# Optimization experiments

Measured on AMD Instinct MI355X. Metric: run time of the kernel, lower is better.

## Reference

```python
"""Hybrid decoder block: adaLN-conditioned macaron SwiGLU FFNs around a parallel, gate-merged pair of token mixers (chunkwise multi-scale retention and differential attention with ALiBi), followed by a final RMSNorm.

Inputs:  x (BATCH, SEQ, D_MODEL) float32, c (BATCH, D_MODEL) float32 conditioning vector, plus per-layer parameters stacked on a leading DEPTH axis.
Output:  (BATCH, SEQ, D_MODEL).
"""
import math
import jax, jax.numpy as jnp
from jax import lax

D_MODEL = 1024
BATCH = 8
SEQ = 2048
DEPTH = 1

RET_HEADS = 4
RET_QK_DIM = D_MODEL // RET_HEADS
RET_V_DIM = 2 * RET_QK_DIM
RET_CHUNK = 128
DIFF_HEAD_DIM = 64
DIFF_HEADS = D_MODEL // (2 * DIFF_HEAD_DIM)
DIFF_V_DIM = 2 * DIFF_HEAD_DIM
Q_BLOCK = 128
D_FF = 2816
N_BRANCH = 2
N_SUB = 3
N_MOD = 3
EPS = 1e-6

RET_QK_W = RET_HEADS * RET_QK_DIM
RET_V_W = RET_HEADS * RET_V_DIM
DIFF_QK_W = DIFF_HEADS * 2 * DIFF_HEAD_DIM
DIFF_V_W = DIFF_HEADS * DIFF_V_DIM
GATE_W = N_BRANCH * D_MODEL
IN_W = 2 * RET_QK_W + 2 * RET_V_W + 2 * DIFF_QK_W + DIFF_V_W + GATE_W
SPLIT_POINTS = (
    RET_QK_W,
    2 * RET_QK_W,
    2 * RET_QK_W + RET_V_W,
    2 * RET_QK_W + 2 * RET_V_W,
    2 * RET_QK_W + 2 * RET_V_W + DIFF_QK_W,
    2 * RET_QK_W + 2 * RET_V_W + 2 * DIFF_QK_W,
    2 * RET_QK_W + 2 * RET_V_W + 2 * DIFF_QK_W + DIFF_V_W,
)


def lambda_init(layer_idx):
    return 0.8 - 0.6 * math.exp(-0.3 * layer_idx)


def rmsnorm(x, g):
    xf = x.astype(jnp.float32)
    y = xf * lax.rsqrt(jnp.mean(xf * xf, axis=-1, keepdims=True) + EPS)
    return (y * g.astype(jnp.float32)).astype(x.dtype)


def modulate(x, g, shift, scale):
    return rmsnorm(x, g) * (1 + scale[:, None, :]) + shift[:, None, :]


def swiglu(h, w_in, w_out):
    a, b = jnp.split(h @ w_in, 2, axis=-1)
    return (jax.nn.silu(a) * b) @ w_out


def retention_chunkwise(q, k, v):
    """Causal multi-scale retention, chunkwise-recurrent form.
    q, k: (B, S, H, dk); v: (B, S, H, dv), float32. Returns (B, S, H, dv)."""
    B, S, H, dk = q.shape
    dv = v.shape[-1]
    C = RET_CHUNK
    N = S // C
    log_g = jnp.log1p(-jnp.exp2(-5.0 - jnp.arange(H, dtype=jnp.float32)))
    pos = jnp.arange(C, dtype=jnp.float32)
    rel = pos[:, None] - pos[None, :]
    decay_intra = jnp.where(rel[None] >= 0,
                            jnp.exp(jnp.maximum(rel, 0.0)[None] * log_g[:, None, None]),
                            0.0)
    xi = jnp.exp((pos + 1.0)[None, :] * log_g[:, None])[..., None]
    zeta = jnp.exp((C - 1.0 - pos)[None, :] * log_g[:, None])[..., None]
    g_chunk = jnp.exp(C * log_g)[:, None, None]

    def to_chunks(t):
        return t.reshape(B, N, C, H, t.shape[-1]).transpose(1, 0, 3, 2, 4)

    def step(R, inp):
        qc, kc, vc = inp
        intra = jnp.einsum('bhcd,bhsd->bhcs', qc, kc) * decay_intra
        o = (jnp.einsum('bhcs,bhse->bhce', intra, vc)
             + jnp.einsum('bhcd,bhde->bhce', qc, R) * xi)
        R = R * g_chunk + jnp.einsum('bhsd,bhse->bhde', kc * zeta, vc)
        return R, o

    R0 = jnp.zeros((B, H, dk, dv), jnp.float32)
    _, o = lax.scan(step, R0, (to_chunks(q), to_chunks(k), to_chunks(v)))
    return o.transpose(1, 0, 3, 2, 4).reshape(B, S, H, dv)


def diff_attention(q, k, v, lam):
    """Causal differential attention with ALiBi, swept over 128-query blocks.
    q, k: (B, H, 2, S, dh) float32; v: (B, H, S, dv) float32. Returns (B, S, H, dv)."""
    B, H, _, S, dh = q.shape
    dv = v.shape[-1]
    nb = S // Q_BLOCK
    scale = dh ** -0.5
    slopes = jnp.exp2(-8.0 * (jnp.arange(H, dtype=jnp.float32) + 1.0) / H)
    kpos = jnp.arange(S)

    def block(i):
        start = i * Q_BLOCK
        qb = lax.dynamic_slice_in_dim(q, start, Q_BLOCK, axis=3)
        qpos = start + jnp.arange(Q_BLOCK)
        dist = (qpos[:, None] - kpos[None, :]).astype(jnp.float32)
        bias = -slopes[:, None, None] * dist
        s = jnp.einsum('bhmqd,bhmkd->bhmqk', qb, k) * scale + bias[None, :, None]
        s = jnp.where(dist >= 0, s, -jnp.inf)
        p = jax.nn.softmax(s, axis=-1)
        a = p[:, :, 0] - lam * p[:, :, 1]
        return jnp.einsum('bhqk,bhkd->bhqd', a, v)

    o = lax.map(block, jnp.arange(nb))
    return o.transpose(1, 0, 3, 2, 4).reshape(B, S, H, dv)


def setup_inputs(seed: int = 0) -> dict:
    key = jax.random.key(seed)
    ks = jax.random.split(key, 18)
    L, D, F = DEPTH, D_MODEL, D_FF
    nrm = lambda k, shape, fan_in: jax.random.normal(k, shape, jnp.float32) * fan_in ** -0.5
    return {
        "x": jax.random.normal(ks[0], (BATCH, SEQ, D), jnp.float32),
        "c": jax.random.normal(ks[1], (BATCH, D), jnp.float32),
        "w_cond": nrm(ks[2], (L, D, N_SUB * N_MOD * D), D),
        "b_cond": 0.01 * jax.random.normal(ks[3], (L, N_SUB * N_MOD * D), jnp.float32),
        "g_norm": 1.0 + 0.02 * jax.random.normal(ks[4], (L, N_SUB, D), jnp.float32),
        "w_ffn1_in": nrm(ks[5], (L, D, 2 * F), D),
        "w_ffn1_out": nrm(ks[6], (L, F, D), F),
        "w_in": nrm(ks[7], (L, D, IN_W), D),
        "w_ret_out": nrm(ks[8], (L, RET_V_W, D), RET_V_W),
        "diff_lambda": 0.1 * jax.random.normal(ks[9], (L, 4, DIFF_HEAD_DIM), jnp.float32),
        "diff_subln": 1.0 + 0.02 * jax.random.normal(ks[10], (L, DIFF_V_DIM), jnp.float32),
        "w_diff_out": nrm(ks[11], (L, DIFF_V_W, D), DIFF_V_W),
        "w_out": nrm(ks[12], (L, D, D), D),
        "w_ffn2_in": nrm(ks[13], (L, D, 2 * F), D),
        "w_ffn2_out": nrm(ks[14], (L, F, D), F),
        "g_final": 1.0 + 0.02 * jax.random.normal(ks[15], (D,), jnp.float32),
    }


def reference(x, c, w_cond, b_cond, g_norm, w_ffn1_in, w_ffn1_out, w_in, w_ret_out,
              diff_lambda, diff_subln, w_diff_out, w_out, w_ffn2_in, w_ffn2_out, g_final):
    B, S, D = x.shape
    c_act = jax.nn.silu(c)
    for l in range(DEPTH):
        mod = (c_act @ w_cond[l] + b_cond[l]).reshape(B, N_SUB, N_MOD, D)

        h = modulate(x, g_norm[l, 0], mod[:, 0, 0], mod[:, 0, 1])
        x = x + 0.5 * mod[:, 0, 2][:, None, :] * swiglu(h, w_ffn1_in[l], w_ffn1_out[l])

        h = modulate(x, g_norm[l, 1], mod[:, 1, 0], mod[:, 1, 1])
        rq, rk, rv, rg, dq, dk_, dv_, gates = jnp.split(h @ w_in[l], SPLIT_POINTS, axis=-1)

        f32 = jnp.float32
        rq = rq.reshape(B, S, RET_HEADS, RET_QK_DIM).astype(f32)
        rk = rk.reshape(B, S, RET_HEADS, RET_QK_DIM).astype(f32) * RET_QK_DIM ** -0.5
        rv = rv.reshape(B, S, RET_HEADS, RET_V_DIM).astype(f32)
        ro = retention_chunkwise(rq, rk, rv)
        mu = jnp.mean(ro, axis=-1, keepdims=True)
        var = jnp.mean(jnp.square(ro - mu), axis=-1, keepdims=True)
        ro = ((ro - mu) * lax.rsqrt(var + EPS)).reshape(B, S, RET_V_W).astype(x.dtype)
        y_ret = (jax.nn.silu(rg) * ro) @ w_ret_out[l]

        lam_init = lambda_init(l)
        lp = diff_lambda[l].astype(f32)
        lam = jnp.exp(jnp.sum(lp[0] * lp[1])) - jnp.exp(jnp.sum(lp[2] * lp[3])) + lam_init
        dq = dq.reshape(B, S, DIFF_HEADS, 2, DIFF_HEAD_DIM).transpose(0, 2, 3, 1, 4).astype(f32)
        dk_ = dk_.reshape(B, S, DIFF_HEADS, 2, DIFF_HEAD_DIM).transpose(0, 2, 3, 1, 4).astype(f32)
        dv_ = dv_.reshape(B, S, DIFF_HEADS, DIFF_V_DIM).transpose(0, 2, 1, 3).astype(f32)
        do = diff_attention(dq, dk_, dv_, lam)
        do = rmsnorm(do, diff_subln[l]) * (1.0 - lam_init)
        y_diff = do.reshape(B, S, DIFF_V_W).astype(x.dtype) @ w_diff_out[l]

        gates = jax.nn.sigmoid(gates.reshape(B, S, N_BRANCH, D))
        y = gates[:, :, 0] * y_ret + gates[:, :, 1] * y_diff
        x = x + mod[:, 1, 2][:, None, :] * (y @ w_out[l])

        h = modulate(x, g_norm[l, 2], mod[:, 2, 0], mod[:, 2, 1])
        x = x + 0.5 * mod[:, 2, 2][:, None, :] * swiglu(h, w_ffn2_in[l], w_ffn2_out[l])

    return rmsnorm(x, g_final)
```

## Files before the change

### kernel.hip

```cpp
#include <hip/hip_runtime.h>
#include <hip/hip_cooperative_groups.h>
#include <cstdio>
#include <cstdint>
namespace cg = cooperative_groups;

#define LAS __attribute__((address_space(3)))
#define DI __device__ __forceinline__
typedef unsigned short bf16_t;
typedef short bf16x8 __attribute__((ext_vector_type(8)));
typedef float f32x4 __attribute__((ext_vector_type(4)));
typedef float f32x16 __attribute__((ext_vector_type(16)));
typedef unsigned u32x4 __attribute__((ext_vector_type(4)));
typedef unsigned u32x2 __attribute__((ext_vector_type(2)));
typedef short s16x4 __attribute__((ext_vector_type(4)));

constexpr int D = 1024, SEQ = 2048, NB = 8, M = NB * SEQ, FF = 2816, INW = 11264, NMOD = 9216;
constexpr int GB = 4, MG = GB * SEQ;
constexpr int C_RQ = 0, C_RK = 1024, C_RV = 2048, C_RG = 4096, C_DQ = 6144, C_DK = 7168, C_DV = 8192, C_GT = 9216;
constexpr float EPS = 1e-6f;
constexpr size_t MiB = 1u << 20;
constexpr size_t WS_CTL = 0, WS_BAR = 16384, CTL_ZERO = 65536, WS_MOD = 65536, WS_W1I = 1 * MiB, WS_W1O = 12 * MiB, WS_WIN = 18 * MiB, WS_WRO = 40 * MiB, WS_WDO = 44 * MiB, WS_WO = 46 * MiB,
                 WS_H = 48 * MiB, WS_BIG = 80 * MiB, WS_END = 256 * MiB;
constexpr int LDS_BYTES = 131072 + 256;

DI unsigned cvt_pk_bf16(float lo, float hi) { unsigned r; asm volatile("v_cvt_pk_bf16_f32 %0, %1, %2" : "=v"(r) : "v"(lo), "v"(hi)); return r; }
DI float bf_lo(unsigned w) { return __uint_as_float(w << 16); }
DI float bf_hi(unsigned w) { return __uint_as_float(w & 0xffff0000u); }
DI float sigmoidf_(float x) { return __builtin_amdgcn_rcpf(1.f + __expf(-x)); }
DI float siluf_(float x) { return x * sigmoidf_(x); }
DI unsigned char* opq(unsigned char* p) { asm volatile("" : "+s"(p)); return p; }
DI int opqi(int v) { asm volatile("" : "+s"(v)); return v; }
DI int olane() { int l = __builtin_amdgcn_mbcnt_hi(~0u, __builtin_amdgcn_mbcnt_lo(~0u, 0u)); asm volatile("" : "+v"(l)); return l; }
DI float wave_sum(float v) {
    int l = __builtin_amdgcn_mbcnt_hi(~0u, __builtin_amdgcn_mbcnt_lo(~0u, 0u)); asm volatile("" : "+v"(l));
#pragma unroll
    for (int o = 1; o < 64; o <<= 1) v += __uint_as_float(__builtin_amdgcn_ds_bpermute((l ^ o) << 2, __float_as_uint(v)));
    return v;
}
DI float xhalf_sum(float v) { auto rr = __builtin_amdgcn_permlane32_swap(__float_as_uint(v), __float_as_uint(v), false, false); return __uint_as_float(rr[0]) + __uint_as_float(rr[1]); }
DI float xhalf_max(float v) { auto rr = __builtin_amdgcn_permlane32_swap(__float_as_uint(v), __float_as_uint(v), false, false); return fmaxf(__uint_as_float(rr[0]), __uint_as_float(rr[1])); }

namespace pg8 {
constexpr int BM = 256, BK = 64, HALF = 128, HTB = HALF * BK * 2, STAGE_BYTES = 8 * HTB, NXCD = 8, WGM = 8;
__host__ __device__ __forceinline__ int lds_byte(int r, int c) { const int st = (r >> 4) * 2 + (c >> 5), rr = r & 15, cc = c & 31, ob = rr * 64 + cc * 2; return st * 1024 + (ob ^ (((ob >> 9) & 1) << 5)); }
__host__ __device__ __forceinline__ void stage_rc(int b, int& R, int& C) { const int st = b / 1024, sb = b % 1024, swz = sb ^ (((sb >> 9) & 1) << 5); R = (st >> 1) * 16 + swz / 64; C = (st & 1) * 32 + (swz % 64) / 2; }
__host__ __device__ __forceinline__ int perm32(int rho) { const int n = rho >> 4, i = rho & 15; return 8 * (i >> 2) + 4 * n + (i & 3); }

struct Unit { int pm, pn; };
struct Gemm { const bf16_t* A; const bf16_t* Bt; int M, N, K, lda, ldb; };

struct StaticOrder {
    int nM, nN, nwg, G, c;
    __host__ __device__ void init(int M_, int N_, int G_, int c_) { nM = M_ / BM; nN = N_ / BM; nwg = nM * nN; G = G_; c = c_; }
    __host__ __device__ bool next(int i, Unit& u) const {
        const long L = (long)i * G + c; if (L >= nwg) return false;
        int wgid = (int)L; { const int q = nwg / NXCD, r = nwg % NXCD, xcd = wgid % NXCD, off = wgid / NXCD; wgid = (xcd < r ? xcd * (q + 1) : r * (q + 1) + (xcd - r) * q) + off; }
        const int nig = WGM * nN, gid = wgid / nig, fm = gid * WGM, gsz = (nM - fm) < WGM ? (nM - fm) : WGM;
        u.pm = fm + ((wgid % nig) % gsz); u.pn = (wgid % nig) / gsz; return true;
    }
};


struct EpiSwiglu {
    static constexpr bool PERM = true;
    bf16_t* U; int ldc;
    DI void operator()(const f32x4 (&acc)[2][2][4][2], const Unit& u, int wr, int wc, int fr, int fq) const {
        const int row0 = u.pm * BM + wr * 64 + fr, col0 = u.pn * 128 + wc * 32 + 8 * fq;
// ... 160 lines not shown
                for (int m = 0; m < 4; ++m)
#pragma unroll
                    for (int n = 0; n < 2; ++n) acc[a][b][m][n] = (f32x4){0.f, 0.f, 0.f, 0.f};
        cur = nxt; cA = nA; cB = nB; ++ui;
        if (wr == 1) PG8_BAR;
    }
    PG8_WAIT_V(0);
    PG8_BAR;
#undef PG8_SA
#undef PG8_SB
#undef PG8_STAGE
#undef PG8_LDA
#undef PG8_LDB
#undef PG8_MMA
#undef PG8_WAIT_V
#undef PG8_WAIT_L
#undef PG8_BAR
#undef PG8_SCHED
}
}

namespace att {
typedef short v4i16_t __attribute__((ext_vector_type(4)));
DI int fsw(int row) { return ((row & 3) << 2) | ((row >> 2) & 3); }
DI s16x4 vtr(LAS const unsigned char* p) { return __builtin_bit_cast(s16x4, __builtin_amdgcn_ds_read_tr16_b64_v4i16((LAS v4i16_t*)p)); }
DI void dma16(const void* g, LAS unsigned char* l) { __builtin_amdgcn_global_load_lds((const unsigned*)g, (LAS unsigned*)l, 16, 0, 0); }
#define MFMA32(a, b, c) __builtin_amdgcn_mfma_f32_32x32x16_bf16((a), (b), (c), 0, 0, 0)
DI bf16x8 pack8(const f32x16& x, int s8) {
    u32x4 p; p.x = cvt_pk_bf16(x[s8 + 0], x[s8 + 1]); p.y = cvt_pk_bf16(x[s8 + 2], x[s8 + 3]); p.z = cvt_pk_bf16(x[s8 + 4], x[s8 + 5]); p.w = cvt_pk_bf16(x[s8 + 6], x[s8 + 7]);
    return __builtin_bit_cast(bf16x8, p);
}
#define WAITV0() asm volatile("s_waitcnt vmcnt(0)" ::: "memory")

DI void diff_unit(LAS unsigned char* lds, bf16_t* P, int b, int head, int qb, float lam, const float* subln, const int wid) {
    const int lane = olane(), r = lane & 31, h = lane >> 5;
    const int mp = wid >> 2, qg = wid & 3, q0 = 128 * qb + 32 * qg, iq = q0 + r;
    bf16_t* rowb = P + (size_t)b * SEQ * INW;
    bf16x8 qf[4];
    { const bf16_t* qp = rowb + (size_t)iq * INW + C_DQ + head * 128 + mp * 64 + 8 * h;
#pragma unroll
      for (int ks = 0; ks < 4; ++ks) qf[ks] = *(const bf16x8*)(qp + 16 * ks); }
    const int NT = 2 * (qb + 1);
    unsigned koff[2], voff[2];
#pragma unroll
    for (int i = 0; i < 2; ++i) { const int L = wid * 2 + i, row = 4 * L + (lane >> 4), p = lane & 15, ch = p ^ fsw(row);
        koff[i] = (unsigned)(row * INW + C_DK + head * 128 + ch * 8) * 2u; voff[i] = (unsigned)(row * INW + C_DV + head * 128 + ch * 8) * 2u; }
    const char* gb = (const char*)rowb;
    const float slope = __builtin_amdgcn_exp2f(-(float)(head + 1));
    const float c2 = slope * 1.4426950408889634f, c2x5 = 5.f * c2;
    const int fr_ = fsw(r);
    int kadr[4];
#pragma unroll
    for (int ks = 0; ks < 4; ++ks) kadr[ks] = 256 * r + 16 * ((8 * mp + 2 * ks + h) ^ fr_);
    const int i16 = lane & 15, q4 = i16 >> 2, p4 = i16 & 3, gg = (lane >> 4) & 1;
    int vlow[2], ebx[4];
#pragma unroll
    for (int jh = 0; jh < 2; ++jh) vlow[jh] = 256 * (8 * jh + 4 * h + q4) + 16 * ((2 * gg + (p4 >> 1)) ^ (2 * jh + h)) + 8 * (p4 & 1);
#pragma unroll
    for (int eb = 0; eb < 4; ++eb) ebx[eb] = 64 * (eb ^ q4);
    int vadr[2][4];
#pragma unroll
    for (int jh = 0; jh < 2; ++jh)
#pragma unroll
        for (int eb = 0; eb < 4; ++eb) vadr[jh][eb] = vlow[jh] + ebx[eb];
    f32x16 o[4];
#pragma unroll
    for (int eb = 0; eb < 4; ++eb) o[eb] = (f32x16){};
    float mrun = 0.f, lrun = 0.f; bool first = true;
#define DIFF_DMA(t, bi) do { const char* src_ = gb + (size_t)(t) * 64 * INW * 2; _Pragma("unroll") for (int i_ = 0; i_ < 2; ++i_) { \
        dma16(src_ + koff[i_], lds + (bi) * 32768 + (wid * 2 + i_) * 1024); dma16(src_ + voff[i_], lds + (bi) * 32768 + 16384 + (wid * 2 + i_) * 1024); } } while (0)
    DIFF_DMA(NT - 1, 0);
    for (int it = 0; it < NT; ++it) {
        const int t = NT - 1 - it;
        WAITV0(); __syncthreads();
        if (it + 1 < NT) DIFF_DMA(t - 1, (it + 1) & 1);
        if (64 * t <= q0 + 31) {
            LAS const unsigned char* Kb = lds + (it & 1) * 32768; LAS const unsigned char* Vb = Kb + 16384;
            const float base = (float)(64 * t + 4 * h - iq) * c2 - mrun;
            f32x16 st[2];
            { float bv = base;
#pragma unroll
              for (int kb = 0; kb < 2; ++kb)
#pragma unroll
                  for (int i = 0; i < 16; ++i) { st[kb][i] = bv; bv += ((i & 3) == 3) ? c2x5 : c2; } }
#pragma unroll
            for (int kb = 0; kb < 2; ++kb) {
#pragma unroll
                for (int ks = 0; ks < 4; ++ks) { const bf16x8 kf = *(const LAS bf16x8*)(Kb + kb * 8192 + kadr[ks]); st[kb] = MFMA32(kf, qf[ks], st[kb]); } }
            __builtin_amdgcn_sched_barrier(0);
            if (64 * t + 63 > q0) {
                const int lim = iq - 64 * t - 4 * h;
#pragma unroll
                for (int kb = 0; kb < 2; ++kb)
#pragma unroll
                    for (int i = 0; i < 16; ++i) if (32 * kb + (i & 3) + 8 * (i >> 2) > lim) st[kb][i] = -INFINITY;
            }
            float mx = fmaxf(st[0][0], st[1][0]);
#pragma unroll
            for (int i = 1; i < 16; ++i) mx = fmaxf(mx, fmaxf(st[0][i], st[1][i]));
            mx = xhalf_max(mx);
            if (first) {
                first = false; mrun = mx;
#pragma unroll
                for (int kb = 0; kb < 2; ++kb)
#pragma unroll
                    for (int i = 0; i < 16; ++i) st[kb][i] -= mx;
            } else if (__any(mx > 5.f)) {
                const float dl = fmaxf(mx, 0.f), alpha = __builtin_amdgcn_exp2f(-dl);
                mrun += dl; lrun *= alpha;
#pragma unroll
                for (int kb = 0; kb < 2; ++kb)
#pragma unroll
                    for (int i = 0; i < 16; ++i) st[kb][i] -= dl;
#pragma unroll
                for (int eb = 0; eb < 4; ++eb) o[eb] = o[eb] * alpha;
            }
            float ls = 0.f;
#pragma unroll
            for (int kb = 0; kb < 2; ++kb)
#pragma unroll
                for (int i = 0; i < 16; ++i) { const float p = __builtin_amdgcn_exp2f(st[kb][i]); st[kb][i] = p; ls += p; }
            lrun += ls;
            bf16x8 pf[4];
#pragma unroll
            for (int s = 0; s < 4; ++s) pf[s] = pack8(st[s >> 1], 8 * (s & 1));
            __builtin_amdgcn_sched_barrier(0);
#pragma unroll
            for (int s = 0; s < 4; ++s) {
#pragma unroll
                for (int eb = 0; eb < 4; ++eb) {
                    const s16x4 lo = vtr(Vb + vadr[0][eb] + 4096 * s), hi = vtr(Vb + vadr[1][eb] + 4096 * s);
                    const bf16x8 vf = __builtin_shufflevector(lo, hi, 0, 1, 2, 3, 4, 5, 6, 7);
                    o[eb] = MFMA32(vf, pf[s], o[eb]);
                }
                __builtin_amdgcn_sched_barrier(0);
            }
        }
    }
#undef DIFF_DMA
    { const float lt = xhalf_sum(lrun), inv = 1.f / lt;
#pragma unroll
      for (int eb = 0; eb < 4; ++eb) o[eb] = o[eb] * inv; }
    __syncthreads();
    LAS float* X = (LAS float*)(lds + qg * 16384);
    if (mp == 1) {
#pragma unroll
        for (int eb = 0; eb < 4; ++eb)
#pragma unroll
            for (int i = 0; i < 16; ++i) X[(eb * 16 + i) * 64 + lane] = o[eb][i];
    }
    __syncthreads();
    if (mp == 0) {
        float ss = 0.f;
#pragma unroll
        for (int eb = 0; eb < 4; ++eb)
#pragma unroll
            for (int i = 0; i < 16; ++i) { const float d = o[eb][i] - lam * X[(eb * 16 + i) * 64 + lane]; o[eb][i] = d; ss += d * d; }
        ss = xhalf_sum(ss);
        const float rs = __builtin_amdgcn_rsqf(ss * (1.f / 128.f) + EPS) * 0.8f;
        bf16_t* op = rowb + (size_t)iq * INW + C_DQ + head * 128 + 4 * h;
#pragma unroll
        for (int eb = 0; eb < 4; ++eb)
#pragma unroll
            for (int g4 = 0; g4 < 4; ++g4) { const int e = 32 * eb + 8 * g4; const f32x4 w = *(const f32x4*)(subln + e + 4 * h);
                u32x2 v; v.x = cvt_pk_bf16(o[eb][4 * g4 + 0] * rs * w[0], o[eb][4 * g4 + 1] * rs * w[1]); v.y = cvt_pk_bf16(o[eb][4 * g4 + 2] * rs * w[2], o[eb][4 * g4 + 3] * rs * w[3]);
                *(u32x2*)(op + e) = v; }
    }
    __syncthreads();
}

DI void ret_unit(LAS unsigned char* lds, bf16_t* P, int b, int head, int qb, const int wid) {
    const int lane = olane(), r = lane & 31, h = lane >> 5;
    const int hh = wid >> 2, qg = wid & 3, q0 = 128 * qb + 32 * qg, iq = q0 + r;
    bf16_t* rowb = P + (size_t)b * SEQ * INW;
    bf16x8 qf[8];
    { const bf16_t* qp = rowb + (size_t)iq * INW + C_RQ + head * 256 + 128 * hh + 8 * h;
#pragma unroll
      for (int ks = 0; ks < 8; ++ks) qf[ks] = *(const bf16x8*)(qp + 16 * ks); }
    const int NT = 4 * (qb + 1);
    unsigned goff[6];
#pragma unroll
    for (int i = 0; i < 6; ++i) { const int L = wid * 6 + i;
        if (L < 16) { const int row = 2 * L + (lane >> 5), pos = lane & 31, ch = (pos & 16) + ((pos & 15) ^ fsw(row)); goff[i] = (unsigned)(row * INW + C_RK + head * 256 + ch * 8) * 2u; }
        else { const int row = L - 16, ch = (lane & 48) + ((lane & 15) ^ fsw(row)); goff[i] = (unsigned)(row * INW + C_RV + head * 512 + ch * 8) * 2u; } }
    const char* gb = (const char*)rowb;
    const float lg = __builtin_amdgcn_logf(1.f - __builtin_amdgcn_exp2f(-5.f - (float)head));
    const int fr_ = fsw(r);
    const int i16 = lane & 15, q4 = i16 >> 2, p4 = i16 & 3, gg = (lane >> 4) & 1;
    int vlow[2], ebx[4];
#pragma unroll
    for (int jh = 0; jh < 2; ++jh) vlow[jh] = 1024 * (8 * jh + 4 * h + q4) + 16 * ((2 * gg + (p4 >> 1)) ^ (2 * jh + h)) + 8 * (p4 & 1) + 512 * hh;
#pragma unroll
    for (int e3 = 0; e3 < 4; ++e3) ebx[e3] = 64 * (e3 ^ q4);
    LAS float* XS = (LAS float*)(lds + 98304 + wid * 4096) + lane;
    LAS const float* XP = (LAS const float*)(lds + 98304 + (wid ^ 4) * 4096) + lane;
    f32x16 o[8];
#pragma unroll
    for (int eb = 0; eb < 8; ++eb) o[eb] = (f32x16){};
#define RET_DMA(t, bi) do { const char* src_ = gb + (size_t)(t) * 32 * INW * 2; _Pragma("unroll") for (int i_ = 0; i_ < 6; ++i_) dma16(src_ + goff[i_], lds + (bi) * 49152 + (wid * 6 + i_) * 1024); } while (0)
    RET_DMA(0, 0);
    for (int t = 0; t < NT; ++t) {
        WAITV0(); __syncthreads();
        if (t + 1 < NT) RET_DMA(t + 1, (t + 1) & 1);
        const bool live = (32 * t <= q0 + 31);
        LAS const unsigned char* Kb = lds + (t & 1) * 49152; LAS const unsigned char* Vb = Kb + 16384;
        f32x16 st = (f32x16){};
        if (live) {
#pragma unroll
            for (int ks = 0; ks < 8; ++ks) { const bf16x8 kf = *(const LAS bf16x8*)(Kb + 512 * r + 256 * hh + 16 * ((2 * ks + h) ^ fr_)); st = MFMA32(kf, qf[ks], st); }
#pragma unroll
            for (int i = 0; i < 16; ++i) XS[i * 64] = st[i];
        }
        __syncthreads();
        if (live) {
#pragma unroll
            for (int i = 0; i < 16; ++i) st[i] += XP[i * 64];
            const float rowf = __builtin_amdgcn_exp2f(lg * (float)(iq - 32 * t - 31));
#pragma unroll
            for (int i = 0; i < 16; ++i) st[i] *= rowf;
            if (32 * t + 31 > q0) {
                const int lim = iq - 32 * t - 4 * h;
#pragma unroll
                for (int i = 0; i < 16; ++i) if ((i & 3) + 8 * (i >> 2) > lim) st[i] = 0.f;
            }
            bf16x8 pf[2];
            pf[0] = pack8(st, 0); pf[1] = pack8(st, 8);
#pragma unroll
            for (int s = 0; s < 2; ++s)
#pragma unroll
                for (int eb = 0; eb < 8; ++eb) {
                    const int co = 256 * (eb >> 2) + 16384 * s;
                    const s16x4 lo = vtr(Vb + vlow[0] + ebx[eb & 3] + co), hi = vtr(Vb + vlow[1] + ebx[eb & 3] + co);
                    const bf16x8 vf = __builtin_shufflevector(lo, hi, 0, 1, 2, 3, 4, 5, 6, 7);
                    o[eb] = MFMA32(vf, pf[s], o[eb]);
                }
        }
    }
#undef RET_DMA
    float s1 = 0.f, s2 = 0.f;
#pragma unroll
    for (int eb = 0; eb < 8; ++eb)
#pragma unroll
        for (int i = 0; i < 16; ++i) { const float v = o[eb][i]; s1 += v; s2 += v * v; }
    s1 = xhalf_sum(s1); s2 = xhalf_sum(s2);
    __syncthreads();
    LAS float* ST = (LAS float*)lds;
    if (h == 0) { ST[(wid * 32 + r) * 2] = s1; ST[(wid * 32 + r) * 2 + 1] = s2; }
    __syncthreads();
    { const float t1 = s1 + ST[((wid ^ 4) * 32 + r) * 2], t2 = s2 + ST[((wid ^ 4) * 32 + r) * 2 + 1];
      const float mean = t1 * (1.f / 512.f); const float var = fmaxf(t2 * (1.f / 512.f) - mean * mean, 0.f);
      const float rstd = __builtin_amdgcn_rsqf(var + EPS);
      bf16_t* op = rowb + (size_t)iq * INW + C_RG + head * 512 + 256 * hh + 4 * h;
#pragma unroll
      for (int eb = 0; eb < 8; ++eb)
#pragma unroll
          for (int g4 = 0; g4 < 4; ++g4) { bf16_t* pp = op + 32 * eb + 8 * g4; const u32x2 gq = *(const u32x2*)pp;
              u32x2 v; v.x = cvt_pk_bf16((o[eb][4 * g4 + 0] - mean) * rstd * bf_lo(gq.x), (o[eb][4 * g4 + 1] - mean) * rstd * bf_hi(gq.x));
              v.y = cvt_pk_bf16((o[eb][4 * g4 + 2] - mean) * rstd * bf_lo(gq.y), (o[eb][4 * g4 + 3] - mean) * rstd * bf_hi(gq.y));
              *(u32x2*)pp = v; } }
    __syncthreads();
}
}

DI void tr_item(const float* W, int K, int N, bf16_t* WT, int mode, LAS float* scr, int item, int lane) {
    const int nblk = N / 32, kb = item / nblk, nb = item % nblk, k0 = 64 * kb, n0 = 32 * nb;
    int rowbase = n0;
    if (mode) { const int which = n0 / FF, j = n0 - which * FF; rowbase = 256 * (j / 128) + 128 * which + (j % 128); }
#pragma unroll 8
    for (int i = 0; i < 32; ++i) { const int kk = 2 * i + (lane >> 5); scr[kk * 33 + (lane & 31)] = W[(size_t)(k0 + kk) * N + n0 + (lane & 31)]; }
    asm volatile("s_waitcnt lgkmcnt(0)" ::: "memory");
    const int c = lane & 7;
#pragma unroll
    for (int j = 0; j < 4; ++j) { const int n = (lane >> 3) + 8 * j; const LAS float* s = scr + (8 * c) * 33 + n;
        u32x4 o; o.x = cvt_pk_bf16(s[0 * 33], s[1 * 33]); o.y = cvt_pk_bf16(s[2 * 33], s[3 * 33]); o.z = cvt_pk_bf16(s[4 * 33], s[5 * 33]); o.w = cvt_pk_bf16(s[6 * 33], s[7 * 33]);
        *(u32x4*)(WT + (size_t)(rowbase + n) * K + k0 + 8 * c) = o; }
    asm volatile("s_waitcnt lgkmcnt(0)" ::: "memory");
}
DI void modulate_rows(const float* X, const float* g, const float* modsub, bf16_t* H, int ngw, const int wid) {
    const int lane = olane(), gw = opqi(blockIdx.x * 8 + wid);
    for (int m = gw; m < M; m += ngw) {
        const float* shift = modsub + (size_t)(m >> 11) * NMOD; const float* scale = shift + D;
        const f32x4* xr = (const f32x4*)(X + (size_t)m * D) + lane;
        f32x4 v[4]; float ss = 0.f;
#pragma unroll
        for (int j = 0; j < 4; ++j) { v[j] = xr[64 * j]; ss += (v[j].x * v[j].x + v[j].y * v[j].y) + (v[j].z * v[j].z + v[j].w * v[j].w); }
// ... 138 lines not shown
#pragma unroll 1
    for (int stage = 0; stage < 2; ++stage) {
        modulate_rows(stage == 0 ? x_in : out, a.in[4] + (stage == 0 ? 0 : 2 * D), mod + (stage == 0 ? 0 : 2 * 3 * D), H, ngw, wid);
        GSYNC();
        { pg8::Gemm g{H, W1I, M, 2 * FF, D, D, D}; pg8::StaticOrder S; S.init(M, 2 * FF, G, (int)blockIdx.x);
          pg8::EpiSwiglu E{BIG, FF};
          pg8::gemm_phase<pg8::EpiSwiglu, pg8::StaticOrder>(lds, g, S, E, wid); }
        GSYNC();
        { pg8::Gemm g{BIG, W1O, M, D, FF, FF, FF}; pg8::StaticOrder S; S.init(M, D, G, (int)blockIdx.x);
          pg8::EpiResid E{stage == 0 ? x_in : out, out, mod + (stage == 0 ? 0 : 2 * 3 * D) + 2 * D, 0.5f, 0};
          pg8::gemm_phase<pg8::EpiResid, pg8::StaticOrder>(lds, g, S, E, wid); }
        GSYNC();
        if (stage == 1) break;

        modulate_rows(out, a.in[4] + D, mod + 3 * D, H, ngw, wid);
        {
            const int lane = olane(), gw = opqi(blockIdx.x * 8 + wid);
            LAS float* scr = (LAS float*)(lds + wid * 16384);
            constexpr int I_FI = (D / 64) * (2 * FF / 32), I_FO = (FF / 64) * (D / 32);
            for (int it = gw; it < I_FI + I_FO; it += ngw) {
                if (it < I_FI) tr_item(a.in[13], D, 2 * FF, W1I, 1, scr, it, lane);
                else tr_item(a.in[14], FF, D, W1O, 0, scr, it - I_FI, lane);
            }
        }
        GSYNC();
        { const int lane = olane(); const float* lp = a.in[9]; const float s01 = wave_sum(lp[lane] * lp[64 + lane]), s23 = wave_sum(lp[128 + lane] * lp[192 + lane]);
          if (wid == 0 && lane == 0) ((LAS float*)sflag)[1] = __expf(s01) - __expf(s23) + 0.2f; }
#pragma unroll 1
        for (int grp = 0; grp < NB / GB; ++grp) {
            { pg8::Gemm g{H + (size_t)grp * MG * D, WIN, MG, INW, D, D, D}; pg8::StaticOrder S; S.init(MG, INW, G, (int)blockIdx.x);
              pg8::EpiProj E{BIG};
              pg8::gemm_phase<pg8::EpiProj, pg8::StaticOrder>(lds, g, S, E, wid); }
            GSYNC();
            for (;;) {
                if (wid == 0 && olane() == 0) sflag[0] = atomicAdd(ctl + 64 * grp, 1u);
                __syncthreads();
                const int u = (int)sflag[0];
                __syncthreads();
                if (u >= 256 + 512) break;
                if (u < 256) { const int qb = 15 - (u >> 4), bh = u & 15; att::ret_unit(lds, BIG, bh >> 2, bh & 3, qb, wid); }
                else { const int j = u - 256, qb = 15 - (j >> 5), bh = j & 31; att::diff_unit(lds, BIG, bh >> 3, bh & 7, qb, ((LAS float*)sflag)[1], a.in[10], wid); }
            }
            GSYNC();
            { pg8::StaticOrder S; S.init(MG, D, G, (int)blockIdx.x);
              { pg8::Gemm g{BIG + C_RG, WRO, MG, D, 2048, INW, 2048}; pg8::EpiY E{BIG, C_GT, 0}; pg8::gemm_phase<pg8::EpiY, pg8::StaticOrder>(lds, g, S, E, wid); }
              { pg8::Gemm g{BIG + C_DQ, WDO, MG, D, D, INW, D}; pg8::EpiY E{BIG, C_GT + D, 1}; pg8::gemm_phase<pg8::EpiY, pg8::StaticOrder>(lds, g, S, E, wid); } }
            GSYNC();
            { pg8::Gemm g{BIG, WO, MG, D, D, INW, D}; pg8::StaticOrder S; S.init(MG, D, G, (int)blockIdx.x);
              float* o2 = out + (size_t)grp * MG * D;
              pg8::EpiResid E{o2, o2, mod + 3 * D + 2 * D, 1.0f, grp * GB};
              pg8::gemm_phase<pg8::EpiResid, pg8::StaticOrder>(lds, g, S, E, wid); }
            GSYNC();
        }
    }
    const int lane = olane(), gw = opqi(blockIdx.x * 8 + wid);
    for (int m = gw; m < M; m += ngw) {
        f32x4* xr = (f32x4*)(out + (size_t)m * D) + lane;
        f32x4 v[4]; float ss = 0.f;
#pragma unroll
        for (int j = 0; j < 4; ++j) { v[j] = xr[64 * j]; ss += (v[j].x * v[j].x + v[j].y * v[j].y) + (v[j].z * v[j].z + v[j].w * v[j].w); }
        const float rstd = __builtin_amdgcn_rsqf(wave_sum(ss) * (1.f / D) + EPS);
#pragma unroll
        for (int j = 0; j < 4; ++j) { const f32x4 gv = *(const f32x4*)(a.in[15] + 4 * (lane + 64 * j)); xr[64 * j] = v[j] * rstd * gv; }
    }
}

extern "C" void kernel_launch(void* const* d_in, const int* in_sizes, int n_in, void* d_out, int out_size, void* d_ws, size_t ws_size, hipStream_t stream) {
    static int grid = 0;
    if (grid == 0) {
        if (n_in != 16 || out_size != M * D || ws_size < WS_END) { fprintf(stderr, "kernel_launch: unexpected problem (n_in %d out %d ws %zu)\n", n_in, out_size, ws_size); grid = -1; return; }
        int dev = 0, cus = 0, per_cu = 0;
        hipGetDevice(&dev); hipDeviceGetAttribute(&cus, hipDeviceAttributeMultiprocessorCount, dev);
        hipFuncSetAttribute((const void*)mega, hipFuncAttributeMaxDynamicSharedMemorySize, LDS_BYTES);
        hipOccupancyMaxActiveBlocksPerMultiprocessor(&per_cu, (const void*)mega, 512, LDS_BYTES);
// ... 13 lines not shown
```

Measured before the change: 1.732 ms.

## Pipeline attention tiles with 4-deep DMA ring and XCD-partitioned work queues

Diff attention now prefetches K/V tiles three ahead in a four-slot LDS ring with partial vmcnt waits instead of a full drain each step. The per-tile bodies are split into templates that software-pipeline the V transposed loads against the MFMAs, and the non-diagonal variant skips the masking and first-tile logic. The dynamic work queue is split into eight per-XCD counters with a cost-ordered interleaving of retention and diff units, so each die mostly works on its own heads and longer units are issued first. The changes add LDS pressure and scheduling complexity, and they rely on the xbar index being defined in the unseen code.

```diff
diff --git a/kernel.hip b/kernel.hip
--- a/kernel.hip
+++ b/kernel.hip
@@ -29,10 +29,12 @@
 DI float sigmoidf_(float x) { return __builtin_amdgcn_rcpf(1.f + __expf(-x)); }
 DI float siluf_(float x) { return x * sigmoidf_(x); }
 DI unsigned char* opq(unsigned char* p) { asm volatile("" : "+s"(p)); return p; }
+DI unsigned opqv(unsigned v) { asm volatile("" : "+v"(v)); return v; }
+DI f32x16 zero16() { float z = 0.f; asm volatile("" : "+v"(z)); f32x16 r; _Pragma("unroll") for (int i = 0; i < 16; ++i) r[i] = z; return r; }
 DI int opqi(int v) { asm volatile("" : "+s"(v)); return v; }
-DI int olane() { int l = __builtin_amdgcn_mbcnt_hi(~0u, __builtin_amdgcn_mbcnt_lo(~0u, 0u)); asm volatile("" : "+v"(l)); return l; }
+DI int olane() { int l; asm volatile("v_mbcnt_lo_u32_b32 %0, -1, 0\n\tv_mbcnt_hi_u32_b32 %0, -1, %0" : "=v"(l)); return l; }
 DI float wave_sum(float v) {
-    int l = __builtin_amdgcn_mbcnt_hi(~0u, __builtin_amdgcn_mbcnt_lo(~0u, 0u)); asm volatile("" : "+v"(l));
+    const int l = olane();
 #pragma unroll
     for (int o = 1; o < 64; o <<= 1) v += __uint_as_float(__builtin_amdgcn_ds_bpermute((l ^ o) << 2, __float_as_uint(v)));
     return v;
@@ -259,7 +261,83 @@
 }
 #define WAITV0() asm volatile("s_waitcnt vmcnt(0)" ::: "memory")
 
-DI void diff_unit(LAS unsigned char* lds, bf16_t* P, int b, int head, int qb, float lam, const float* subln, const int wid) {
+template <bool DIAG>
+DI void diff_tile(f32x16 (&o)[4], float& mrun, float& lrun, bool& first, const bf16x8 (&qf)[4], LAS unsigned char* lds, const int bufi, const unsigned K0, const unsigned V0a, const unsigned V0b,
+                  const int t, const int iq, const int h, const int q0, const float c2, const float c2x5) {
+#define DV_LOAD(L, Hh, g_) do { _Pragma("unroll") for (int e2 = 0; e2 < 2; ++e2) { L[e2] = vtr((LAS const unsigned char*)(size_t)(va0 ^ (64 * (2 * ((g_) & 1) + e2))) + 4096 * ((g_) >> 1)); Hh[e2] = vtr((LAS const unsigned char*)(size_t)(va1 ^ (64 * (2 * ((g_) & 1) + e2))) + 4096 * ((g_) >> 1)); } } while (0)
+#define DV_MMA(L, Hh, g_) do { _Pragma("unroll") for (int e2 = 0; e2 < 2; ++e2) { const bf16x8 vf = __builtin_shufflevector(L[e2], Hh[e2], 0, 1, 2, 3, 4, 5, 6, 7); o[2 * ((g_) & 1) + e2] = MFMA32(vf, pf[(g_) >> 1], o[2 * ((g_) & 1) + e2]); } } while (0)
+            const unsigned kbase = (unsigned)(size_t)lds + (bufi) * 32768;
+            const unsigned ka = opqv(kbase + K0), va0 = opqv(kbase + 16384 + V0a), va1 = opqv(kbase + 16384 + V0b);
+            const float base = (float)(64 * t + 4 * h - iq) * c2 - mrun;
+            f32x16 st[2];
+            { float bv = base;
+#pragma unroll
+              for (int kb = 0; kb < 2; ++kb)
+#pragma unroll
+                  for (int i = 0; i < 16; ++i) { st[kb][i] = bv; bv += ((i & 3) == 3) ? c2x5 : c2; } }
+            { bf16x8 kf[8];
+#pragma unroll
+              for (int kb = 0; kb < 2; ++kb)
+#pragma unroll
+                  for (int ks = 0; ks < 4; ++ks) kf[kb * 4 + ks] = *(const LAS bf16x8*)((size_t)(ka ^ (32 * ks)) + kb * 8192);
+              __builtin_amdgcn_sched_barrier(0);
+#pragma unroll
+              for (int ks = 0; ks < 4; ++ks)
+#pragma unroll
+                  for (int kb = 0; kb < 2; ++kb) st[kb] = MFMA32(kf[kb * 4 + ks], qf[ks], st[kb]); }
+            s16x4 vl0[2], vh0[2], vl1[2], vh1[2];
+            __builtin_amdgcn_sched_barrier(0);
+            DV_LOAD(vl0, vh0, 0);
+            __builtin_amdgcn_sched_barrier(0);
+            if (DIAG && 64 * t + 63 > q0) {
+                const int lim = iq - 64 * t - 4 * h;
+#pragma unroll
+                for (int kb = 0; kb < 2; ++kb)
+#pragma unroll
+                    for (int i = 0; i < 16; ++i) if (32 * kb + (i & 3) + 8 * (i >> 2) > lim) st[kb][i] = -INFINITY;
+            }
+            float mx = fmaxf(st[0][0], st[1][0]);
+#pragma unroll
+            for (int i = 1; i < 16; ++i) mx = fmaxf(mx, fmaxf(st[0][i], st[1][i]));
+            mx = xhalf_max(mx);
+            if (DIAG && first) {
+                first = false; mrun = mx;
+#pragma unroll
+                for (int kb = 0; kb < 2; ++kb)
+#pragma unroll
+                    for (int i = 0; i < 16; ++i) st[kb][i] -= mx;
+            } else if (__any(mx > 5.f)) {
+                const float dl = fmaxf(mx, 0.f), alpha = __builtin_amdgcn_exp2f(-dl);
+                mrun += dl; lrun *= alpha;
+#pragma unroll
+                for (int kb = 0; kb < 2; ++kb)
+#pragma unroll
+                    for (int i = 0; i < 16; ++i) st[kb][i] -= dl;
+#pragma unroll
+                for (int eb = 0; eb < 4; ++eb) o[eb] = o[eb] * alpha;
+            }
+            float ls = 0.f;
+#pragma unroll
+            for (int kb = 0; kb < 2; ++kb)
+#pragma unroll
+                for (int i = 0; i < 16; ++i) { const float p = __builtin_amdgcn_exp2f(st[kb][i]); st[kb][i] = p; ls += p; }
+            lrun += ls;
+            bf16x8 pf[4];
+#pragma unroll
+            for (int s = 0; s < 4; ++s) pf[s] = pack8(st[s >> 1], 8 * (s & 1));
+            __builtin_amdgcn_sched_barrier(0);
+            DV_LOAD(vl1, vh1, 1); __builtin_amdgcn_sched_barrier(0); DV_MMA(vl0, vh0, 0); __builtin_amdgcn_sched_barrier(0);
+            DV_LOAD(vl0, vh0, 2); __builtin_amdgcn_sched_barrier(0); DV_MMA(vl1, vh1, 1); __builtin_amdgcn_sched_barrier(0);
+            DV_LOAD(vl1, vh1, 3); __builtin_amdgcn_sched_barrier(0); DV_MMA(vl0, vh0, 2); __builtin_amdgcn_sched_barrier(0);
+            DV_LOAD(vl0, vh0, 4); __builtin_amdgcn_sched_barrier(0); DV_MMA(vl1, vh1, 3); __builtin_amdgcn_sched_barrier(0);
+            DV_LOAD(vl1, vh1, 5); __builtin_amdgcn_sched_barrier(0); DV_MMA(vl0, vh0, 4); __builtin_amdgcn_sched_barrier(0);
+            DV_LOAD(vl0, vh0, 6); __builtin_amdgcn_sched_barrier(0); DV_MMA(vl1, vh1, 5); __builtin_amdgcn_sched_barrier(0);
+            DV_LOAD(vl1, vh1, 7); __builtin_amdgcn_sched_barrier(0); DV_MMA(vl0, vh0, 6); __builtin_amdgcn_sched_barrier(0);
+            DV_MMA(vl1, vh1, 7);
+#undef DV_LOAD
+#undef DV_MMA
+}
+DI void diff_unit(LAS unsigned char* lds, bf16_t* P, int b, int head, int qb, const LAS float* lamp, const float* subln, const int wid) {
     const int lane = olane(), r = lane & 31, h = lane >> 5;
     const int mp = wid >> 2, qg = wid & 3, q0 = 128 * qb + 32 * qg, iq = q0 + r;
     bf16_t* rowb = P + (size_t)b * SEQ * INW;
@@ -276,93 +354,37 @@
     const float slope = __builtin_amdgcn_exp2f(-(float)(head + 1));
     const float c2 = slope * 1.4426950408889634f, c2x5 = 5.f * c2;
     const int fr_ = fsw(r);
-    int kadr[4];
-#pragma unroll
-    for (int ks = 0; ks < 4; ++ks) kadr[ks] = 256 * r + 16 * ((8 * mp + 2 * ks + h) ^ fr_);
+    const unsigned K0 = 256 * r + 16 * ((8 * mp + h) ^ fr_);
     const int i16 = lane & 15, q4 = i16 >> 2, p4 = i16 & 3, gg = (lane >> 4) & 1;
     int vlow[2], ebx[4];
 #pragma unroll
     for (int jh = 0; jh < 2; ++jh) vlow[jh] = 256 * (8 * jh + 4 * h + q4) + 16 * ((2 * gg + (p4 >> 1)) ^ (2 * jh + h)) + 8 * (p4 & 1);
 #pragma unroll
     for (int eb = 0; eb < 4; ++eb) ebx[eb] = 64 * (eb ^ q4);
-    int vadr[2][4];
-#pragma unroll
-    for (int jh = 0; jh < 2; ++jh)
-#pragma unroll
-        for (int eb = 0; eb < 4; ++eb) vadr[jh][eb] = vlow[jh] + ebx[eb];
+    const unsigned V0a = vlow[0] + 64 * q4, V0b = vlow[1] + 64 * q4;
     f32x16 o[4];
 #pragma unroll
-    for (int eb = 0; eb < 4; ++eb) o[eb] = (f32x16){};
+    for (int eb = 0; eb < 4; ++eb) o[eb] = zero16();
     float mrun = 0.f, lrun = 0.f; bool first = true;
 #define DIFF_DMA(t, bi) do { const char* src_ = gb + (size_t)(t) * 64 * INW * 2; _Pragma("unroll") for (int i_ = 0; i_ < 2; ++i_) { \
         dma16(src_ + koff[i_], lds + (bi) * 32768 + (wid * 2 + i_) * 1024); dma16(src_ + voff[i_], lds + (bi) * 32768 + 16384 + (wid * 2 + i_) * 1024); } } while (0)
-    DIFF_DMA(NT - 1, 0);
-    for (int it = 0; it < NT; ++it) {
+    WAITV0();
+    DIFF_DMA(NT - 1, 0); DIFF_DMA(NT - 2, 1); if (NT > 2) DIFF_DMA(NT - 3, 2);
+    for (int it = 0; it < 2; ++it) {
         const int t = NT - 1 - it;
-        WAITV0(); __syncthreads();
-        if (it + 1 < NT) DIFF_DMA(t - 1, (it + 1) & 1);
-        if (64 * t <= q0 + 31) {
-            LAS const unsigned char* Kb = lds + (it & 1) * 32768; LAS const unsigned char* Vb = Kb + 16384;
-            const float base = (float)(64 * t + 4 * h - iq) * c2 - mrun;
-            f32x16 st[2];
-            { float bv = base;
-#pragma unroll
-              for (int kb = 0; kb < 2; ++kb)
-#pragma unroll
-                  for (int i = 0; i < 16; ++i) { st[kb][i] = bv; bv += ((i & 3) == 3) ? c2x5 : c2; } }
-#pragma unroll
-            for (int kb = 0; kb < 2; ++kb) {
-#pragma unroll
-                for (int ks = 0; ks < 4; ++ks) { const bf16x8 kf = *(const LAS bf16x8*)(Kb + kb * 8192 + kadr[ks]); st[kb] = MFMA32(kf, qf[ks], st[kb]); } }
-            __builtin_amdgcn_sched_barrier(0);
-            if (64 * t + 63 > q0) {
-                const int lim = iq - 64 * t - 4 * h;
-#pragma unroll
-                for (int kb = 0; kb < 2; ++kb)
-#pragma unroll
-                    for (int i = 0; i < 16; ++i) if (32 * kb + (i & 3) + 8 * (i >> 2) > lim) st[kb][i] = -INFINITY;
-            }
-            float mx = fmaxf(st[0][0], st[1][0]);
-#pragma unroll
-            for (int i = 1; i < 16; ++i) mx = fmaxf(mx, fmaxf(st[0][i], st[1][i]));
-            mx = xhalf_max(mx);
-            if (first) {
-                first = false; mrun = mx;
-#pragma unroll
-                for (int kb = 0; kb < 2; ++kb)
-#pragma unroll
-                    for (int i = 0; i < 16; ++i) st[kb][i] -= mx;
-            } else if (__any(mx > 5.f)) {
-                const float dl = fmaxf(mx, 0.f), alpha = __builtin_amdgcn_exp2f(-dl);
-                mrun += dl; lrun *= alpha;
-#pragma unroll
-                for (int kb = 0; kb < 2; ++kb)
-#pragma unroll
-                    for (int i = 0; i < 16; ++i) st[kb][i] -= dl;
-#pragma unroll
-                for (int eb = 0; eb < 4; ++eb) o[eb] = o[eb] * alpha;
-            }
-            float ls = 0.f;
-#pragma unroll
-            for (int kb = 0; kb < 2; ++kb)
-#pragma unroll
-                for (int i = 0; i < 16; ++i) { const float p = __builtin_amdgcn_exp2f(st[kb][i]); st[kb][i] = p; ls += p; }
-            lrun += ls;
-            bf16x8 pf[4];
-#pragma unroll
-            for (int s = 0; s < 4; ++s) pf[s] = pack8(st[s >> 1], 8 * (s & 1));
-            __builtin_amdgcn_sched_barrier(0);
-#pragma unroll
-            for (int s = 0; s < 4; ++s) {
-#pragma unroll
-                for (int eb = 0; eb < 4; ++eb) {
-                    const s16x4 lo = vtr(Vb + vadr[0][eb] + 4096 * s), hi = vtr(Vb + vadr[1][eb] + 4096 * s);
-                    const bf16x8 vf = __builtin_shufflevector(lo, hi, 0, 1, 2, 3, 4, 5, 6, 7);
-                    o[eb] = MFMA32(vf, pf[s], o[eb]);
-                }
-                __builtin_amdgcn_sched_barrier(0);
-            }
-        }
+        if (it + 2 < NT) asm volatile("s_waitcnt vmcnt(8)\n\ts_barrier" ::: "memory");
+        else if (it + 1 < NT) asm volatile("s_waitcnt vmcnt(4)\n\ts_barrier" ::: "memory");
+        else asm volatile("s_waitcnt vmcnt(0)\n\ts_barrier" ::: "memory");
+        if (it + 3 < NT) DIFF_DMA(t - 3, (it + 3) & 3);
+        if (64 * t <= q0 + 31) diff_tile<true>(o, mrun, lrun, first, qf, lds, it & 3, K0, V0a, V0b, t, iq, h, q0, c2, c2x5);
+    }
+    for (int it = 2; it < NT; ++it) {
+        const int t = NT - 1 - it;
+        if (it + 2 < NT) asm volatile("s_waitcnt vmcnt(8)\n\ts_barrier" ::: "memory");
+        else if (it + 1 < NT) asm volatile("s_waitcnt vmcnt(4)\n\ts_barrier" ::: "memory");
+        else asm volatile("s_waitcnt vmcnt(0)\n\ts_barrier" ::: "memory");
+        if (it + 3 < NT) DIFF_DMA(t - 3, (it + 3) & 3);
+        diff_tile<false>(o, mrun, lrun, first, qf, lds, it & 3, K0, V0a, V0b, t, iq, h, q0, c2, c2x5);
     }
 #undef DIFF_DMA
     { const float lt = xhalf_sum(lrun), inv = 1.f / lt;
@@ -370,32 +392,79 @@
       for (int eb = 0; eb < 4; ++eb) o[eb] = o[eb] * inv; }
     __syncthreads();
     LAS float* X = (LAS float*)(lds + qg * 16384);
+    const int lane3 = olane();
     if (mp == 1) {
 #pragma unroll
         for (int eb = 0; eb < 4; ++eb)
 #pragma unroll
-            for (int i = 0; i < 16; ++i) X[(eb * 16 + i) * 64 + lane] = o[eb][i];
+            for (int i = 0; i < 16; ++i) X[(eb * 16 + i) * 64 + lane3] = o[eb][i];
     }
     __syncthreads();
     if (mp == 0) {
+        const int lane2 = olane(), h2 = lane2 >> 5, iq2 = q0 + (lane2 & 31);
+        const float lam = lamp[0];
         float ss = 0.f;
 #pragma unroll
         for (int eb = 0; eb < 4; ++eb)
 #pragma unroll
-            for (int i = 0; i < 16; ++i) { const float d = o[eb][i] - lam * X[(eb * 16 + i) * 64 + lane]; o[eb][i] = d; ss += d * d; }
+            for (int i = 0; i < 16; ++i) { const float d = o[eb][i] - lam * X[(eb * 16 + i) * 64 + lane2]; o[eb][i] = d; ss += d * d; }
         ss = xhalf_sum(ss);
         const float rs = __builtin_amdgcn_rsqf(ss * (1.f / 128.f) + EPS) * 0.8f;
-        bf16_t* op = rowb + (size_t)iq * INW + C_DQ + head * 128 + 4 * h;
+        bf16_t* op = rowb + (size_t)iq2 * INW + C_DQ + head * 128 + 4 * h2;
 #pragma unroll
         for (int eb = 0; eb < 4; ++eb)
 #pragma unroll
-            for (int g4 = 0; g4 < 4; ++g4) { const int e = 32 * eb + 8 * g4; const f32x4 w = *(const f32x4*)(subln + e + 4 * h);
+            for (int g4 = 0; g4 < 4; ++g4) { const int e = 32 * eb + 8 * g4; const f32x4 w = *(const f32x4*)(subln + e + 4 * h2);
                 u32x2 v; v.x = cvt_pk_bf16(o[eb][4 * g4 + 0] * rs * w[0], o[eb][4 * g4 + 1] * rs * w[1]); v.y = cvt_pk_bf16(o[eb][4 * g4 + 2] * rs * w[2], o[eb][4 * g4 + 3] * rs * w[3]);
                 *(u32x2*)(op + e) = v; }
     }
     __syncthreads();
 }
 
+template <bool DIAG>
+DI void ret_tile(f32x16 (&o)[8], const bf16x8 (&qf)[8], LAS unsigned char* lds, const int bufi, const unsigned K0, const unsigned V0a, const unsigned V0b, LAS float* XS, LAS const float* XP,
+                 const int t, const int iq, const int h, const int q0, const float lg) {
+#define RV_LOAD(L, Hh, g_) do { _Pragma("unroll") for (int e3 = 0; e3 < 4; ++e3) { L[e3] = vtr((LAS const unsigned char*)(size_t)(va0 ^ (64 * e3)) + 256 * ((g_) & 1) + 16384 * ((g_) >> 1)); Hh[e3] = vtr((LAS const unsigned char*)(size_t)(va1 ^ (64 * e3)) + 256 * ((g_) & 1) + 16384 * ((g_) >> 1)); } } while (0)
+#define RV_MMA(L, Hh, g_) do { _Pragma("unroll") for (int e3 = 0; e3 < 4; ++e3) { const bf16x8 vf = __builtin_shufflevector(L[e3], Hh[e3], 0, 1, 2, 3, 4, 5, 6, 7); o[4 * ((g_) & 1) + e3] = MFMA32(vf, pf[(g_) >> 1], o[4 * ((g_) & 1) + e3]); } } while (0)
+    const bool live = !DIAG || (32 * t <= q0 + 31);
+    const unsigned kbase = (unsigned)(size_t)lds + bufi * 49152;
+    const unsigned ka = opqv(kbase + K0), va0 = opqv(kbase + 16384 + V0a), va1 = opqv(kbase + 16384 + V0b);
+    f32x16 st = zero16();
+    if (live) {
+        { bf16x8 kf[8];
+#pragma unroll
+          for (int ks = 0; ks < 8; ++ks) kf[ks] = *(const LAS bf16x8*)(size_t)(ka ^ (32 * ks));
+          __builtin_amdgcn_sched_barrier(0);
+#pragma unroll
+          for (int ks = 0; ks < 8; ++ks) st = MFMA32(kf[ks], qf[ks], st); }
+#pragma unroll
+        for (int i = 0; i < 16; ++i) XS[i * 64] = st[i];
+    }
+    __syncthreads();
+    if (live) {
+#pragma unroll
+        for (int i = 0; i < 16; ++i) st[i] += XP[i * 64];
+        const float rowf = __builtin_amdgcn_exp2f(lg * (float)(iq - 32 * t - 31));
+#pragma unroll
+        for (int i = 0; i < 16; ++i) st[i] *= rowf;
+        if (DIAG && 32 * t + 31 > q0) {
+            const int lim = iq - 32 * t - 4 * h;
+#pragma unroll
+            for (int i = 0; i < 16; ++i) if ((i & 3) + 8 * (i >> 2) > lim) st[i] = 0.f;
+        }
+        bf16x8 pf[2];
+        pf[0] = pack8(st, 0); pf[1] = pack8(st, 8);
+        s16x4 vl0[4], vh0[4], vl1[4], vh1[4];
+        __builtin_amdgcn_sched_barrier(0);
+        RV_LOAD(vl0, vh0, 0); __builtin_amdgcn_sched_barrier(0);
+        RV_LOAD(vl1, vh1, 1); __builtin_amdgcn_sched_barrier(0); RV_MMA(vl0, vh0, 0); __builtin_amdgcn_sched_barrier(0);
+        RV_LOAD(vl0, vh0, 2); __builtin_amdgcn_sched_barrier(0); RV_MMA(vl1, vh1, 1); __builtin_amdgcn_sched_barrier(0);
+        RV_LOAD(vl1, vh1, 3); __builtin_amdgcn_sched_barrier(0); RV_MMA(vl0, vh0, 2); __builtin_amdgcn_sched_barrier(0);
+        RV_MMA(vl1, vh1, 3);
+    }
+#undef RV_LOAD
+#undef RV_MMA
+}
 DI void ret_unit(LAS unsigned char* lds, bf16_t* P, int b, int head, int qb, const int wid) {
     const int lane = olane(), r = lane & 31, h = lane >> 5;
     const int hh = wid >> 2, qg = wid & 3, q0 = 128 * qb + 32 * qg, iq = q0 + r;
@@ -419,49 +488,19 @@
     for (int jh = 0; jh < 2; ++jh) vlow[jh] = 1024 * (8 * jh + 4 * h + q4) + 16 * ((2 * gg + (p4 >> 1)) ^ (2 * jh + h)) + 8 * (p4 & 1) + 512 * hh;
 #pragma unroll
     for (int e3 = 0; e3 < 4; ++e3) ebx[e3] = 64 * (e3 ^ q4);
+    const unsigned V0a = vlow[0] + 64 * q4, V0b = vlow[1] + 64 * q4;
+    const unsigned K0 = 512 * r + 256 * hh + 16 * (h ^ fr_);
     LAS float* XS = (LAS float*)(lds + 98304 + wid * 4096) + lane;
     LAS const float* XP = (LAS const float*)(lds + 98304 + (wid ^ 4) * 4096) + lane;
     f32x16 o[8];
 #pragma unroll
-    for (int eb = 0; eb < 8; ++eb) o[eb] = (f32x16){};
+    for (int eb = 0; eb < 8; ++eb) o[eb] = zero16();
 #define RET_DMA(t, bi) do { const char* src_ = gb + (size_t)(t) * 32 * INW * 2; _Pragma("unroll") for (int i_ = 0; i_ < 6; ++i_) dma16(src_ + goff[i_], lds + (bi) * 49152 + (wid * 6 + i_) * 1024); } while (0)
     RET_DMA(0, 0);
     for (int t = 0; t < NT; ++t) {
         WAITV0(); __syncthreads();
         if (t + 1 < NT) RET_DMA(t + 1, (t + 1) & 1);
-        const bool live = (32 * t <= q0 + 31);
-        LAS const unsigned char* Kb = lds + (t & 1) * 49152; LAS const unsigned char* Vb = Kb + 16384;
-        f32x16 st = (f32x16){};
-        if (live) {
-#pragma unroll
-            for (int ks = 0; ks < 8; ++ks) { const bf16x8 kf = *(const LAS bf16x8*)(Kb + 512 * r + 256 * hh + 16 * ((2 * ks + h) ^ fr_)); st = MFMA32(kf, qf[ks], st); }
-#pragma unroll
-            for (int i = 0; i < 16; ++i) XS[i * 64] = st[i];
-        }
-        __syncthreads();
-        if (live) {
-#pragma unroll
-            for (int i = 0; i < 16; ++i) st[i] += XP[i * 64];
-            const float rowf = __builtin_amdgcn_exp2f(lg * (float)(iq - 32 * t - 31));
-#pragma unroll
-            for (int i = 0; i < 16; ++i) st[i] *= rowf;
-            if (32 * t + 31 > q0) {
-                const int lim = iq - 32 * t - 4 * h;
-#pragma unroll
-                for (int i = 0; i < 16; ++i) if ((i & 3) + 8 * (i >> 2) > lim) st[i] = 0.f;
-            }
-            bf16x8 pf[2];
-            pf[0] = pack8(st, 0); pf[1] = pack8(st, 8);
-#pragma unroll
-            for (int s = 0; s < 2; ++s)
-#pragma unroll
-                for (int eb = 0; eb < 8; ++eb) {
-                    const int co = 256 * (eb >> 2) + 16384 * s;
-                    const s16x4 lo = vtr(Vb + vlow[0] + ebx[eb & 3] + co), hi = vtr(Vb + vlow[1] + ebx[eb & 3] + co);
-                    const bf16x8 vf = __builtin_shufflevector(lo, hi, 0, 1, 2, 3, 4, 5, 6, 7);
-                    o[eb] = MFMA32(vf, pf[s], o[eb]);
-                }
-        }
+        ret_tile<true>(o, qf, lds, t & 1, K0, V0a, V0b, XS, XP, t, iq, h, q0, lg);
     }
 #undef RET_DMA
     float s1 = 0.f, s2 = 0.f;
@@ -472,12 +511,13 @@
     s1 = xhalf_sum(s1); s2 = xhalf_sum(s2);
     __syncthreads();
     LAS float* ST = (LAS float*)lds;
-    if (h == 0) { ST[(wid * 32 + r) * 2] = s1; ST[(wid * 32 + r) * 2 + 1] = s2; }
-    __syncthreads();
-    { const float t1 = s1 + ST[((wid ^ 4) * 32 + r) * 2], t2 = s2 + ST[((wid ^ 4) * 32 + r) * 2 + 1];
+    const int lane2 = olane(), r2 = lane2 & 31, h2 = lane2 >> 5, iq2 = q0 + r2;
+    if (h2 == 0) { ST[(wid * 32 + r2) * 2] = s1; ST[(wid * 32 + r2) * 2 + 1] = s2; }
+    __syncthreads();
+    { const float t1 = s1 + ST[((wid ^ 4) * 32 + r2) * 2], t2 = s2 + ST[((wid ^ 4) * 32 + r2) * 2 + 1];
       const float mean = t1 * (1.f / 512.f); const float var = fmaxf(t2 * (1.f / 512.f) - mean * mean, 0.f);
       const float rstd = __builtin_amdgcn_rsqf(var + EPS);
-      bf16_t* op = rowb + (size_t)iq * INW + C_RG + head * 512 + 256 * hh + 4 * h;
+      bf16_t* op = rowb + (size_t)iq2 * INW + C_RG + head * 512 + 256 * hh + 4 * h2;
 #pragma unroll
       for (int eb = 0; eb < 8; ++eb)
 #pragma unroll
@@ -682,14 +722,23 @@
               pg8::EpiProj E{BIG};
               pg8::gemm_phase<pg8::EpiProj, pg8::StaticOrder>(lds, g, S, E, wid); }
             GSYNC();
-            for (;;) {
-                if (wid == 0 && olane() == 0) sflag[0] = atomicAdd(ctl + 64 * grp, 1u);
-                __syncthreads();
-                const int u = (int)sflag[0];
-                __syncthreads();
-                if (u >= 256 + 512) break;
-                if (u < 256) { const int qb = 15 - (u >> 4), bh = u & 15; att::ret_unit(lds, BIG, bh >> 2, bh & 3, qb, wid); }
-                else { const int j = u - 256, qb = 15 - (j >> 5), bh = j & 31; att::diff_unit(lds, BIG, bh >> 3, bh & 7, qb, ((LAS float*)sflag)[1], a.in[10], wid); }
+            for (int kx = 0; kx < 8; ++kx) {
+                const int xq = (int)((xbar.x + (unsigned)kx) & 7u);
+                for (;;) {
+                    if (wid == 0 && olane() == 0) sflag[0] = atomicAdd(ctl + 64 * (grp * 8 + xq), 1u);
+                    __syncthreads();
+                    const int u = (int)sflag[0];
+                    __syncthreads();
+                    if (u >= 96) break;
+                    int rem = u, typ = 0, qb = 0, which = 0;
+                    for (int k = 32; k >= 1; --k) {
+                        if (!(k & 1)) { if (rem < 2) { typ = 0; qb = (k >> 1) - 1; which = rem; break; } rem -= 2; }
+                        if (k <= 16) { if (rem < 4) { typ = 1; qb = k - 1; which = rem; break; } rem -= 4; }
+                    }
+                    const int bh = xq + 8 * which;
+                    if (typ == 0) att::ret_unit(lds, BIG, bh >> 2, bh & 3, qb, wid);
+                    else att::diff_unit(lds, BIG, bh >> 3, bh & 7, qb, (const LAS float*)sflag + 1, a.in[10], wid);
+                }
             }
             GSYNC();
             { pg8::StaticOrder S; S.init(MG, D, G, (int)blockIdx.x);
```

Measured after the change: 1.731 ms. No clear change (-0.1%).
